# Kernel tuning notes

Measured on AMD Instinct MI355X. Metric: run time of the kernel, lower is better.

## Reference

```python
import jax, jax.numpy as jnp
from jax import lax

D_MODEL = 1024
BATCH = 8
SEQ = 4096
DEPTH = 4

GRID_W = 64
CTX_LEN = 256
HEAD_DIM = 64
A_HEADS = 6
A_W = A_HEADS * HEAD_DIM
W_LORA = 64
A_LORA = 64
G_LORA = 128
A_COLS = 3 * A_W + W_LORA + A_LORA + G_LORA
B_GROUPS = 4
B_W = B_GROUPS * HEAD_DIM
CHUNK = 128
B_COLS = 2 * B_W
C_HEADS = 6
C_KV_HEADS = 2
C_GROUP = C_HEADS // C_KV_HEADS
C_W = C_HEADS * HEAD_DIM
C_KV_W = C_KV_HEADS * HEAD_DIM
C_COLS = C_W + 2 * C_KV_W
Q_BLOCK = 128
ROPE_THETA = 10000.0
ROPE_PAIRS = HEAD_DIM // 4
MIX_W = A_W + B_W + C_W
IN_COLS = A_COLS + B_COLS + C_COLS
D_FF = -(-8 * D_MODEL // (3 * 256)) * 256
NORM_EPS = 1e-6
GN_EPS = 64e-5


def rmsnorm(x, g):
    xf = x.astype(jnp.float32)
    y = xf * lax.rsqrt(jnp.mean(xf * xf, axis=-1, keepdims=True) + NORM_EPS)
    return (y * g.astype(jnp.float32)).astype(x.dtype)


def modulate(h, shift, scale):
    return h * (1 + scale) + shift


def swiglu(h, w1, w2):
    gate, up = jnp.split(h @ w1, 2, axis=-1)
    return (jax.nn.silu(gate) * up) @ w2


def short_conv3(z, w):
    zp = jnp.pad(z, ((0, 0), (1, 1), (0, 0)))
    return zp[:, :-2] * w[0] + zp[:, 1:-1] * w[1] + zp[:, 2:] * w[2]


def rope1d(x, ang):
    half = x.shape[-1] // 2
    cos = jnp.cos(ang).astype(x.dtype)
    sin = jnp.sin(ang).astype(x.dtype)
    x1, x2 = x[..., :half], x[..., half:]
    return jnp.concatenate([x1 * cos - x2 * sin, x2 * cos + x1 * sin], axis=-1)


def rope2d(x, ang_row, ang_col):
    half = HEAD_DIM // 2
    return jnp.concatenate([rope1d(x[..., :half], ang_row[None, :, None, :]),
                            rope1d(x[..., half:], ang_col[None, :, None, :])], axis=-1)


def heads(t):
    return t.reshape(t.shape[:-1] + (t.shape[-1] // HEAD_DIM, HEAD_DIM))


def rwkv_prepare(zA, conv, w0, w_up, a0, a_up, g_up, k_k, k_a):
    zA = short_conv3(zA, conv)
    r, k, v, wd, ad, gd = jnp.split(
        zA, [A_W, 2 * A_W, 3 * A_W, 3 * A_W + W_LORA, 3 * A_W + W_LORA + A_LORA], axis=-1)
    w_pre = (w0[:, None, None, :] + jnp.einsum('btr,drc->dbtc', jnp.tanh(wd), w_up)).astype(jnp.float32)
    decay = jnp.exp(-jnp.exp(-jax.nn.softplus(-w_pre) - 0.5))
    a = jax.nn.sigmoid(a0[:, None, None, :] + jnp.einsum('btr,drc->dbtc', ad, a_up))
    g = jax.nn.sigmoid(gd) @ g_up
    kk = heads(k * k_k).astype(jnp.float32)
    kk = kk / jnp.maximum(jnp.sqrt(jnp.sum(kk * kk, axis=-1, keepdims=True)), 1e-12)
    k_dir = k[None] * (1 + (a - 1) * k_a)
    return heads(r), heads(decay), heads(k_dir), heads(v), kk, heads(a), g


def _two_dirs(fwd, bwd):
    return jnp.moveaxis(jnp.stack([fwd, jnp.flip(bwd, axis=1)]).astype(jnp.float32), 2, 0)


def rwkv_scan(r, decay, k_dir, v, kk, a, state0):
    def step(S, inp):
        r_t, w_t, k_t, v_t, kk_t, a_t = inp
        sa = jnp.einsum('dbhij,dbhj->dbhi', S, -kk_t)
        S = S * w_t[..., None, :] + sa[..., :, None] * (kk_t * a_t)[..., None, :] + v_t[..., :, None] * k_t[..., None, :]
        return S, jnp.einsum('dbhij,dbhj->dbhi', S, r_t)
    xs = (_two_dirs(r, r), _two_dirs(decay[0], decay[1]), _two_dirs(k_dir[0], k_dir[1]),
          _two_dirs(v, v), _two_dirs(kk, kk), _two_dirs(a[0], a[1]))
    S, y = lax.scan(step, state0, xs)
    y = jnp.moveaxis(y, 0, 2)
    return y[0] + jnp.flip(y[1], axis=1), S


def rwkv_output(y_sum, r, k_dir, v, g, r_k, ln_g, ln_b, dtype):
    mu = jnp.mean(y_sum, axis=-1, keepdims=True)
    var = jnp.mean(jnp.square(y_sum - mu), axis=-1, keepdims=True)
    yn = ((y_sum - mu) * lax.rsqrt(var + GN_EPS)).reshape(y_sum.shape[:2] + (A_W,))
    yn = yn * ln_g.astype(jnp.float32) + ln_b.astype(jnp.float32)
    bonus = jnp.sum((r[None] * k_dir * r_k).astype(jnp.float32), axis=(0, -1))[..., None] * v.astype(jnp.float32)
    out = (yn + bonus.reshape(yn.shape)) * g.astype(jnp.float32)
    return out.astype(dtype)


def spatial_gate(zB, norm_g, sg_w, sg_b):
    zB = jax.nn.gelu(zB)
    u, v = jnp.split(zB, 2, axis=-1)
    n_b, t = v.shape[:2]
    v = rmsnorm(v.reshape(n_b, t, B_GROUPS, HEAD_DIM), norm_g.reshape(B_GROUPS, HEAD_DIM))
    v = v.reshape(n_b, t // CHUNK, CHUNK, B_GROUPS, HEAD_DIM)
    mixed = jnp.einsum('gpq,bnqgc->bnpgc', sg_w, v) + sg_b.T[:, :, None]
    return u * mixed.reshape(n_b, t, B_W)


def _split_qkv(zC):
    q, k, v = jnp.split(zC, [C_W, C_W + C_KV_W], axis=-1)
    return heads(q), heads(k), heads(v)


def _attend(q, keys, vals):
    s = jnp.einsum('bqhgd,bkhd->bhgqk', q, keys).astype(jnp.float32) * (HEAD_DIM ** -0.5)
    p = jax.nn.softmax(s, axis=-1).astype(vals.dtype)
    return jnp.einsum('bhgqk,bkhd->bqhgd', p, vals)


def gqa_attention(zC, zCc, q_g, k_g, ang_row, ang_col, need_ctx_out):
    q, k, v = _split_qkv(zC)
    qc, kc, vc = _split_qkv(zCc)
    q = rope2d(rmsnorm(q, q_g), ang_row, ang_col)
    k = rope2d(rmsnorm(k, k_g), ang_row, ang_col)
    kc = rmsnorm(kc, k_g)
    k_all = jnp.concatenate([k, kc], axis=1)
    v_all = jnp.concatenate([v, vc], axis=1)
    n_b, t = q.shape[:2]
    qb = q.reshape(n_b, t // Q_BLOCK, Q_BLOCK, C_KV_HEADS, C_GROUP, HEAD_DIM).swapaxes(0, 1)
    o = lax.map(lambda qblk: _attend(qblk, k_all, v_all), qb)
    o = o.swapaxes(0, 1).reshape(n_b, t, C_W)
    oc = None
    if need_ctx_out:
        qc = rmsnorm(qc, q_g).reshape(qc.shape[:2] + (C_KV_HEADS, C_GROUP, HEAD_DIM))
        oc = _attend(qc, kc, vc).reshape(qc.shape[:2] + (C_W,))
    return o, oc


def hybrid_layer(x, xc, c_act, cc_act, ang_row, ang_col, need_ctx_out,
                 n1, n2, ada_w, ada_b, w_in, conv, w0, w_up, a0, a_up, g_up, k_k, k_a, r_k,
                 ln_g, ln_b, sg_norm, sg_w, sg_b, q_g, k_g, w_out, w1, w2):
    sh1, sc1, g1, sh2, sc2, g2 = jnp.split((c_act @ ada_w + ada_b)[:, None, :], 6, axis=-1)
    shc1, scc1, gc1, shc2, scc2, gc2 = jnp.split(cc_act @ ada_w + ada_b, 6, axis=-1)
    z = modulate(rmsnorm(x, n1), sh1, sc1) @ w_in
    zc = modulate(rmsnorm(xc, n1), shc1, scc1) @ w_in
    zA, zB, zC = jnp.split(z, [A_COLS, A_COLS + B_COLS], axis=-1)
    zAc, zBc, zCc = jnp.split(zc, [A_COLS, A_COLS + B_COLS], axis=-1)

    pa = (conv, w0, w_up, a0, a_up, g_up, k_k, k_a)
    rc, dc, kdc, vcc, kkc, ac, gcA = rwkv_prepare(zAc, *pa)
    state0 = jnp.zeros((2, x.shape[0], A_HEADS, HEAD_DIM, HEAD_DIM), jnp.float32)
    yc, state_ctx = rwkv_scan(rc, dc, kdc, vcc, kkc, ac, state0)
    r, d, kd, v, kk, a, gA = rwkv_prepare(zA, *pa)
    y, _ = rwkv_scan(r, d, kd, v, kk, a, state_ctx)
    oA = rwkv_output(y, r, kd, v, gA, r_k, ln_g, ln_b, x.dtype)
    oB = spatial_gate(zB, sg_norm, sg_w, sg_b)
    oC, oCc = gqa_attention(zC, zCc, q_g, k_g, ang_row, ang_col, need_ctx_out)

    x = x + g1 * (jnp.concatenate([oA, oB, oC], axis=-1) @ w_out)
    x = x + g2 * swiglu(modulate(rmsnorm(x, n2), sh2, sc2), w1, w2)
    if need_ctx_out:
        oAc = rwkv_output(yc, rc, kdc, vcc, gcA, r_k, ln_g, ln_b, xc.dtype)
        oBc = spatial_gate(zBc, sg_norm, sg_w, sg_b)
        xc = xc + gc1 * (jnp.concatenate([oAc, oBc, oCc], axis=-1) @ w_out)
        xc = xc + gc2 * swiglu(modulate(rmsnorm(xc, n2), shc2, scc2), w1, w2)
    return x, xc


def setup_inputs(seed: int = 0) -> dict:
    key = jax.random.key(seed)
    ks = jax.random.split(key, 32)
    f32 = jnp.float32

    def nrm(k, shape, scale):
        return jax.random.normal(k, shape, f32) * scale

    conv_base = jnp.array([0.25, 0.8, 0.25], f32)[None, :, None]
    return {
        "x": nrm(ks[0], (BATCH, SEQ, D_MODEL), 1.0),
        "c": nrm(ks[1], (BATCH, D_MODEL), 1.0),
        "ctx": nrm(ks[2], (BATCH, CTX_LEN, D_MODEL), 1.0),
        "c_ctx": nrm(ks[3], (D_MODEL,), 1.0),
        "norm1_g": 1.0 + nrm(ks[4], (DEPTH, D_MODEL), 0.05),
        "norm2_g": 1.0 + nrm(ks[5], (DEPTH, D_MODEL), 0.05),
        "ada_w": nrm(ks[6], (DEPTH, D_MODEL, 6 * D_MODEL), 0.5 * D_MODEL ** -0.5),
        "ada_b": nrm(ks[7], (DEPTH, 6 * D_MODEL), 0.02),
        "w_in": nrm(ks[8], (DEPTH, D_MODEL, IN_COLS), D_MODEL ** -0.5),
        "rwkv_conv": conv_base + nrm(ks[9], (DEPTH, 3, A_COLS), 0.05),
        "rwkv_w0": jax.random.uniform(ks[10], (DEPTH, 2, A_W), f32, -5.0, 0.5),
        "rwkv_w_up": nrm(ks[11], (DEPTH, 2, W_LORA, A_W), 0.5 * W_LORA ** -0.5),
        "rwkv_a0": nrm(ks[12], (DEPTH, 2, A_W), 0.5),
        "rwkv_a_up": nrm(ks[13], (DEPTH, 2, A_LORA, A_W), 0.5 * A_LORA ** -0.5),
        "rwkv_g_up": nrm(ks[14], (DEPTH, G_LORA, A_W), G_LORA ** -0.5),
        "rwkv_k_k": 0.85 + nrm(ks[15], (DEPTH, A_W), 0.05),
        "rwkv_k_a": 1.0 + nrm(ks[16], (DEPTH, A_W), 0.05),
        "rwkv_r_k": nrm(ks[17], (DEPTH, A_HEADS, HEAD_DIM), 0.1),
        "rwkv_ln_g": 1.0 + nrm(ks[18], (DEPTH, A_W), 0.05),
        "rwkv_ln_b": nrm(ks[19], (DEPTH, A_W), 0.02),
        "sg_norm_g": 1.0 + nrm(ks[20], (DEPTH, B_W), 0.05),
        "sg_w": nrm(ks[21], (DEPTH, B_GROUPS, CHUNK, CHUNK), CHUNK ** -0.5),
        "sg_b": 1.0 + nrm(ks[22], (DEPTH, B_GROUPS, CHUNK), 0.05),
        "q_norm_g": 1.0 + nrm(ks[23], (DEPTH, HEAD_DIM), 0.05),
        "k_norm_g": 1.0 + nrm(ks[24], (DEPTH, HEAD_DIM), 0.05),
        "w_out": nrm(ks[25], (DEPTH, MIX_W, D_MODEL), MIX_W ** -0.5),
        "ffn_w1": nrm(ks[26], (DEPTH, D_MODEL, 2 * D_FF), D_MODEL ** -0.5),
        "ffn_w2": nrm(ks[27], (DEPTH, D_FF, D_MODEL), D_FF ** -0.5),
        "final_norm_g": 1.0 + nrm(ks[28], (D_MODEL,), 0.05),
    }


def reference(x, c, ctx, c_ctx, norm1_g, norm2_g, ada_w, ada_b, w_in, rwkv_conv, rwkv_w0, rwkv_w_up,
              rwkv_a0, rwkv_a_up, rwkv_g_up, rwkv_k_k, rwkv_k_a, rwkv_r_k, rwkv_ln_g, rwkv_ln_b,
              sg_norm_g, sg_w, sg_b, q_norm_g, k_norm_g, w_out, ffn_w1, ffn_w2, final_norm_g):
    n_tok = x.shape[1]
    ROWS = n_tok // GRID_W
    row = jnp.repeat(jnp.arange(ROWS, dtype=jnp.float32), GRID_W)
    col = jnp.tile(jnp.arange(GRID_W, dtype=jnp.float32), ROWS)
    inv_freq = ROPE_THETA ** (-jnp.arange(ROPE_PAIRS, dtype=jnp.float32) / ROPE_PAIRS)
    ang_row = row[:, None] * inv_freq[None, :]
    ang_col = col[:, None] * inv_freq[None, :]
    c_act = jax.nn.silu(c)
    cc_act = jax.nn.silu(c_ctx)
# ... rest of the reference not shown
```

## Files before the change

kernel.hip:

```cpp
#include <hip/hip_runtime.h>
#include <hip/hip_bf16.h>
#include <hip/hip_cooperative_groups.h>
#include <cstdio>
namespace cg = cooperative_groups;

typedef __attribute__((ext_vector_type(8))) short bf16x8;
typedef __attribute__((ext_vector_type(4))) float f32x4;
typedef unsigned short u16;
typedef __attribute__((ext_vector_type(2))) float float2v;

#define DEV __device__ __forceinline__
DEV int tid_l() { int t = threadIdx.x; asm volatile("" : "+v"(t)); return t; }
DEV int bid_l() { int b = blockIdx.x; asm volatile("" : "+s"(b)); return b; }

constexpr int DM = 1024, NBATCH = 8, SEQ = 4096, DEPTH = 4, CTXL = 256;
constexpr int MC = NBATCH * CTXL;
constexpr int ML = NBATCH * SEQ;
constexpr int MT = MC + ML;
constexpr int INC = 2560, DFF = 2816;
constexpr int NMT = MT / 128;
#ifndef PROBE_MASK
#define PROBE_MASK 0
#endif
#define SCAN_REP 1
// ... 169 lines not shown
  const int gw = bid_l() * 4 + (tid >> 6), nw = gridDim.x * 4;
  const float* lat = from_input ? p.x : p.out;
  const float* cx = from_input ? p.ctx : p.xc;
  for (int r0 = row_lo + gw; r0 < MT; r0 += 4 * nw) {
    float4 v[4][4];
#pragma unroll
    for (int u = 0; u < 4; ++u) {
      const int r = r0 + u * nw;
      if (r < MT) {
        const float* src = r < MC ? cx + (size_t)r * DM : lat + (size_t)(r - MC) * DM;
#pragma unroll
        for (int i = 0; i < 4; ++i) v[u][i] = *(const float4*)(src + i * 256 + lane * 4);
      }
    }
#pragma unroll
    for (int u = 0; u < 4; ++u) {
      const int r = r0 + u * nw;
      if (r < MT) {
        const int s = r < MC ? 8 : (r - MC) >> 12;
        const float* md = p.mods + ((size_t)l * 9 + s) * 6144;
        float ss = 0.f;
#pragma unroll
        for (int i = 0; i < 4; ++i) ss += v[u][i].x * v[u][i].x + v[u][i].y * v[u][i].y + v[u][i].z * v[u][i].z + v[u][i].w * v[u][i].w;
        ss = wave_sum(ss);
        const float rstd = rsqrtf(ss * (1.f / DM) + 1e-6f);
#pragma unroll
        for (int i = 0; i < 4; ++i) {
          const int c = i * 256 + lane * 4;
          float4 gg = *(const float4*)(g + c);
          float4 sh = *(const float4*)(md + shoff + c);
          float4 sc = *(const float4*)(md + scoff + c);
          float o0 = v[u][i].x * rstd * gg.x * (1.f + sc.x) + sh.x;
          float o1 = v[u][i].y * rstd * gg.y * (1.f + sc.y) + sh.y;
          float o2 = v[u][i].z * rstd * gg.z * (1.f + sc.z) + sh.z;
          float o3 = v[u][i].w * rstd * gg.w * (1.f + sc.w) + sh.w;
          uint2 o;
          o.x = pk2(o0, o1);
          o.y = pk2(o2, o3);
          *(uint2*)(p.act + (size_t)r * DM + c) = o;
        }
      }
    }
  }
}

DEV void final_norm(const P& p) {
  const int tid = tid_l();
  const int lane = tid & 63;
  const int gw = bid_l() * 4 + (tid >> 6), nw = gridDim.x * 4;
  for (int r0 = gw; r0 < ML; r0 += 4 * nw) {
    float4 v[4][4];
#pragma unroll
    for (int u = 0; u < 4; ++u) {
      const int r = r0 + u * nw;
      if (r < ML) {
#pragma unroll
        for (int i = 0; i < 4; ++i) v[u][i] = *(const float4*)(p.out + (size_t)r * DM + i * 256 + lane * 4);
      }
    }
#pragma unroll
    for (int u = 0; u < 4; ++u) {
      const int r = r0 + u * nw;
      if (r < ML) {
        float ss = 0.f;
#pragma unroll
        for (int i = 0; i < 4; ++i) ss += v[u][i].x * v[u][i].x + v[u][i].y * v[u][i].y + v[u][i].z * v[u][i].z + v[u][i].w * v[u][i].w;
        ss = wave_sum(ss);
        const float rstd = rsqrtf(ss * (1.f / DM) + 1e-6f);
#pragma unroll
        for (int i = 0; i < 4; ++i) {
          const int c = i * 256 + lane * 4;
          float4 gg = *(const float4*)(p.fng + c);
          float4 o;
          o.x = v[u][i].x * rstd * gg.x;
          o.y = v[u][i].y * rstd * gg.y;
          o.z = v[u][i].z * rstd * gg.z;
          o.w = v[u][i].w * rstd * gg.w;
          *(float4*)(p.out + (size_t)r * DM + c) = o;
        }
      }
    }
  }
}

enum { EPI_Z = 0, EPI_RES = 1, EPI_SWIGLU = 2 };

template <int EPI>
DEV void gemm_phase(const P& p, int l, const u16* __restrict__ A, int lda, const u16* __restrict__ Bt, int K, int NT,
                           int mt_lo, int goff, char* smem, int dry = 0) {
  const int tid = tid_l(), lane = tid & 63, wid = tid >> 6, wr = wid >> 1, wc = wid & 1, l15 = lane & 15, quad = lane >> 4;
  const int nmt = NMT - mt_lo;
  const int nk = K / 64;
  const int npn = NT >> 2;
  const int npatch = (nmt >> 4) * npn;
  const int tmax = ((npatch + 7) >> 3) * 512;
#define G_MAP(T, OK, M0, N0)                                                                        \
  {                                                                                                 \
    const int xcd_ = (T)&7, sidx_ = (T) >> 3;                                                       \
    const int gp_ = (sidx_ >> 6) * 8 + xcd_;                                                        \
    OK = (T) < tmax && gp_ < npatch;                                                                \
    const int within_ = sidx_ & 63;                                                                 \
    M0 = (mt_lo + (gp_ / npn) * 16 + (within_ & 15)) * 128;                                         \
    N0 = ((gp_ % npn) * 4 + (within_ >> 4)) * 128;                                                  \
  }
  uint4 xa0, xa1, xa2, xa3, xb0, xb1, xb2, xb3, ya0, ya1, ya2, ya3, yb0, yb1, yb2, yb3;
  int t = bid_l();
  bool have;
  int m0, n0;
  G_MAP(t, have, m0, n0);
  const u16* Ag = A + (size_t)(m0 + (tid >> 3)) * lda + (tid & 7) * 8;
  const u16* Bg = Bt + (size_t)(n0 + (tid >> 3)) * K + (tid & 7) * 8;
  bool primed = false;
  while (have) {
    f32x4 acc[4][4];
#pragma unroll
    for (int i = 0; i < 4; ++i)
#pragma unroll
      for (int j = 0; j < 4; ++j) acc[i][j] = f32x4{0.f, 0.f, 0.f, 0.f};
#define G_GL(P, KT)                                                          \
    {                                                                        \
      const int k0_ = (KT)*64;                                               \
      P##a0 = *(const uint4*)(Ag + k0_);                                     \
      P##b0 = *(const uint4*)(Bg + k0_);                                     \
      P##a1 = *(const uint4*)(Ag + (size_t)32 * lda + k0_);                  \
      P##b1 = *(const uint4*)(Bg + (size_t)32 * K + k0_);                    \
      P##a2 = *(const uint4*)(Ag + (size_t)64 * lda + k0_);                  \
      P##b2 = *(const uint4*)(Bg + (size_t)64 * K + k0_);                    \
      P##a3 = *(const uint4*)(Ag + (size_t)96 * lda + k0_);                  \
      P##b3 = *(const uint4*)(Bg + (size_t)96 * K + k0_);                    \
    }
#define G_LS(P, BUF)                                                         \
    {                                                                        \
      char* Aw_ = smem + (BUF)*32768;                                        \
      *(uint4*)(Aw_ + swz((tid >> 3), tid & 7)) = P##a0;                     \
      *(uint4*)(Aw_ + 16384 + swz((tid >> 3), tid & 7)) = P##b0;             \
      *(uint4*)(Aw_ + swz((tid >> 3) + 32, tid & 7)) = P##a1;                \
      *(uint4*)(Aw_ + 16384 + swz((tid >> 3) + 32, tid & 7)) = P##b1;        \
      *(uint4*)(Aw_ + swz((tid >> 3) + 64, tid & 7)) = P##a2;                \
      *(uint4*)(Aw_ + 16384 + swz((tid >> 3) + 64, tid & 7)) = P##b2;        \
      *(uint4*)(Aw_ + swz((tid >> 3) + 96, tid & 7)) = P##a3;                \
      *(uint4*)(Aw_ + 16384 + swz((tid >> 3) + 96, tid & 7)) = P##b3;        \
    }
#define G_COMPUTE(BUF)                                                                                             \
    {                                                                                                              \
      const char* As = smem + (BUF)*32768;                                                                         \
      const char* Bs = As + 16384;                                                                                 \
      _Pragma("unroll") for (int kh = 0; kh < 2; ++kh) {                                                           \
        bf16x8 a[4], b[4];                                                                                         \
        _Pragma("unroll") for (int mi = 0; mi < 4; ++mi)                                                           \
            a[mi] = *(const bf16x8*)(As + swz(wr * 64 + mi * 16 + l15, kh * 4 + quad));                            \
        _Pragma("unroll") for (int ni = 0; ni < 4; ++ni)                                                           \
            b[ni] = *(const bf16x8*)(Bs + swz(wc * 64 + ni * 16 + l15, kh * 4 + quad));                            \
        _Pragma("unroll") for (int mi = 0; mi < 4; ++mi)                                                           \
            _Pragma("unroll") for (int ni = 0; ni < 4; ++ni) acc[mi][ni] = mfma16(a[mi], b[ni], acc[mi][ni]);      \
      }                                                                                                            \
    }
    if (!primed) {
      G_GL(x, 0);
      G_GL(y, 1);
    }
    G_LS(x, 0);
    if (2 < nk) G_GL(x, 2);
    __syncthreads();
    for (int kt = 0; kt < nk; kt += 2) {
      G_COMPUTE(0);
      G_LS(y, 1);
      if (kt + 3 < nk) G_GL(y, kt + 3);
      __syncthreads();
      G_COMPUTE(1);
      if (kt + 2 < nk) G_LS(x, 0);
      if (kt + 4 < nk) G_GL(x, kt + 4);
      __syncthreads();
    }
    const int em0 = m0, en0 = n0;
    t += gridDim.x;
    G_MAP(t, have, m0, n0);
    if (have) {
      Ag = A + (size_t)(m0 + (tid >> 3)) * lda + (tid & 7) * 8;
      Bg = Bt + (size_t)(n0 + (tid >> 3)) * K + (tid & 7) * 8;
      G_GL(x, 0);
      G_GL(y, 1);
      primed = true;
    }
    if (dry) {
      if (acc[0][0][0] == 1.2345e33f) p.bonus[0] = acc[1][1][1] + acc[2][2][2] + acc[3][3][3];
      continue;
    }
    const int cw0 = en0 + wc * 64;
    if constexpr (EPI == EPI_Z) {
      if (cw0 < 1920) {
#pragma unroll
        for (int mi = 0; mi < 4; ++mi)
#pragma unroll
          for (int j = 0; j < 4; ++j) {
            const int r = em0 + wr * 64 + mi * 16 + quad * 4 + j;
#pragma unroll
            for (int ni = 0; ni < 4; ++ni) p.z[(size_t)r * INC + cw0 + ni * 16 + l15] = f2bf(acc[mi][ni][j]);
            __builtin_amdgcn_sched_barrier(0);
          }
      } else {
        const int hh = (cw0 - 1920) >> 6;
        if (hh < 8) {
          const float* gp = (hh < 6 ? p.q_g : p.k_g) + l * 64;
          float gv[4];
#pragma unroll
          for (int ni = 0; ni < 4; ++ni) gv[ni] = gp[ni * 16 + l15];
          const float qs = hh < 6 ? 0.125f : 1.f;
#pragma unroll
          for (int mi = 0; mi < 4; ++mi)
#pragma unroll
            for (int j = 0; j < 4; ++j) {
              const int r = em0 + wr * 64 + mi * 16 + quad * 4 + j;
              float ss = 0.f;
#pragma unroll
              for (int ni = 0; ni < 4; ++ni) ss += acc[mi][ni][j] * acc[mi][ni][j];
              ss = red16_sum(ss);
              const float rstd = rsqrtf(ss * (1.f / 64.f) + 1e-6f);
              float yv[4];
#pragma unroll
              for (int ni = 0; ni < 4; ++ni) yv[ni] = acc[mi][ni][j] * rstd * gv[ni];
              if (r >= MC) {
                const int tt = (r - MC) & 4095;
                const int prow = tt >> 6, pcol = tt & 63;
                const float2 cr = *(const float2*)(p.rope + (prow * 16 + l15) * 2);
                const float2 cc = *(const float2*)(p.rope + (pcol * 16 + l15) * 2);
                float a0 = yv[0] * cr.x - yv[1] * cr.y, a1 = yv[1] * cr.x + yv[0] * cr.y;
                float a2 = yv[2] * cc.x - yv[3] * cc.y, a3 = yv[3] * cc.x + yv[2] * cc.y;
                yv[0] = a0; yv[1] = a1; yv[2] = a2; yv[3] = a3;
              }
#pragma unroll
              for (int ni = 0; ni < 4; ++ni) p.z[(size_t)r * INC + cw0 + ni * 16 + l15] = f2bf(yv[ni] * qs);
              __builtin_amdgcn_sched_barrier(0);
            }
        } else {
          const int kvh = hh - 8;
#pragma unroll
          for (int mi = 0; mi < 4; ++mi) {
            const int r0 = em0 + wr * 64 + mi * 16 + quad * 4;
#pragma unroll
            for (int ni = 0; ni < 4; ++ni) {
              const int d = ni * 16 + l15;
              uint2 o;
              o.x = pk2(acc[mi][ni][0], acc[mi][ni][1]);
              o.y = pk2(acc[mi][ni][2], acc[mi][ni][3]);
              if (r0 < MC) {
                const int b = r0 >> 8, tt = r0 & 255;
                *(uint2*)(p.vTc + ((size_t)((b * 2 + kvh) * 64 + d)) * CTXL + tt) = o;
              } else {
                const int rr = r0 - MC;
                const int b = rr >> 12, tt = rr & 4095;
                *(uint2*)(p.vTl + ((size_t)((b * 2 + kvh) * 64 + d)) * SEQ + tt) = o;
              }
            }
          }
        }
      }
    } else if constexpr (EPI == EPI_RES) {
      const int s = em0 < MC ? 8 : (em0 - MC) >> 12;
      const float* gate = p.mods + ((size_t)l * 9 + s) * 6144 + goff;
      float gv[4];
#pragma unroll
      for (int ni = 0; ni < 4; ++ni) gv[ni] = gate[cw0 + ni * 16 + l15];
#pragma unroll
      for (int mi = 0; mi < 4; ++mi)
#pragma unroll
        for (int j = 0; j < 4; ++j) {
          const int r = em0 + wr * 64 + mi * 16 + quad * 4 + j;
          const float* src;
          if (l == 0 && goff == 2048) src = r < MC ? p.ctx + (size_t)r * DM : p.x + (size_t)(r - MC) * DM;
          else src = r < MC ? p.xc + (size_t)r * DM : p.out + (size_t)(r - MC) * DM;
          float* dst = r < MC ? p.xc + (size_t)r * DM : p.out + (size_t)(r - MC) * DM;
#pragma unroll
          for (int ni = 0; ni < 4; ++ni) {
            const int c = cw0 + ni * 16 + l15;
            dst[c] = src[c] + gv[ni] * acc[mi][ni][j];
          }
          __builtin_amdgcn_sched_barrier(0);
        }
    } else {
      const int hc0 = (en0 >> 1) + wc * 32;
#pragma unroll
      for (int mi = 0; mi < 4; ++mi)
#pragma unroll
        for (int j = 0; j < 4; ++j) {
          const int r = em0 + wr * 64 + mi * 16 + quad * 4 + j;
#pragma unroll
          for (int pp = 0; pp < 2; ++pp) {
            float gt = acc[mi][2 * pp][j], up = acc[mi][2 * pp + 1][j];
            p.h[(size_t)r * DFF + hc0 + pp * 16 + l15] = f2bf(siluf_(gt) * up);
          }
          __builtin_amdgcn_sched_barrier(0);
        }
    }
  }
}
#undef G_GL
#undef G_LS
#undef G_COMPUTE
#undef G_MAP

template <int LPR>
DEV float red_lpr(float v) {
  v += dppf<0xB1>(v);
  v += dppf<0x4E>(v);
  if (LPR >= 8) v += dppf<0x141>(v);
  if (LPR >= 16) v += dppf<0x140>(v);
  return v;
}

constexpr int SCAN_LPR = 8;
constexpr int SCAN_RPB = 256 / SCAN_LPR;
constexpr int SCAN_NPART = 64 / SCAN_RPB;
constexpr int SCAN_JL = 64 / SCAN_LPR;
constexpr int SCAN_ITEMS = 96 * SCAN_NPART;

DEV float red8_sum(float v) {
  v += dppf<0xB1>(v);
  v += dppf<0x4E>(v);
  v += dppf<0x141>(v);
  return v;
}
DEV float tanh_fast(float x) {
  float e = __expf(2.f * x);
  return 1.f - 2.f * __builtin_amdgcn_rcpf(1.f + e);
}

struct ChunkPos { int len, rowbase, tlo; };
DEV ChunkPos chunk_pos(int c, int d, int b) {
  ChunkPos cp;
  const int s0 = c * 16;
  int pos0;
  if (s0 < 256) { cp.len = 256; pos0 = s0; cp.rowbase = b * 256; }
  else { cp.len = 4096; pos0 = s0 - 256; cp.rowbase = MC + b * 4096; }
  cp.tlo = d ? (cp.len - 16 - pos0) : pos0;
  return cp;
}

constexpr int SC_R = 0, SC_KD = 12288, SC_V = 24576, SC_W = 30720, SC_KA = 38912, SC_NKK = 47104;

DEV void cvt8(const uint4 u, float4& lo, float4& hi) {
  lo.x = __uint_as_float(u.x << 16); lo.y = __uint_as_float(u.x & 0xffff0000u);
  lo.z = __uint_as_float(u.y << 16); lo.w = __uint_as_float(u.y & 0xffff0000u);
  hi.x = __uint_as_float(u.z << 16); hi.y = __uint_as_float(u.z & 0xffff0000u);
  hi.z = __uint_as_float(u.w << 16); hi.w = __uint_as_float(u.w & 0xffff0000u);
}

DEV void scan_item(const P& p, int l, int item, char* smem) {
  const int tid = tid_l(), lane = tid & 63, wid = tid >> 6, l15 = lane & 15, quad = lane >> 4;
  constexpr int LPR = SCAN_LPR, RPB = SCAN_RPB, JL = SCAN_JL, NV = RPB / 8;
  const int scan = item / SCAN_NPART, part = item % SCAN_NPART;
  const int d = scan / 48, b = (scan % 48) / 6, h = scan % 6;
  const int rloc = tid / LPR, jq = tid % LPR;
  const int irow = part * RPB + rloc;
  const int j0 = jq * JL;

  const int c_ts = (tid & 127) >> 3, c_ch = tid & 7;
  const int c_col = (tid < 128 ? 0 : 384) + h * 64 + c_ch * 8;
  const int v_ts = tid / NV, v_ch = tid % NV;
  const int v_col = 768 + h * 64 + part * RPB + v_ch * 8;

  const int n2 = wid * 16 + l15;
  bf16x8 bW[2], bA[2];
  {
    const u16* wb = p.wUpT + ((size_t)(l * 2 + d) * 384 + h * 64 + n2) * 64 + quad * 8;
    const u16* ab = p.aUpT + ((size_t)(l * 2 + d) * 384 + h * 64 + n2) * 64 + quad * 8;
    bW[0] = *(const bf16x8*)(wb);
    bW[1] = *(const bf16x8*)(wb + 32);
    bA[0] = *(const bf16x8*)(ab);
    bA[1] = *(const bf16x8*)(ab + 32);
  }
  const float w0v = p.w0[(size_t)(l * 2 + d) * 384 + h * 64 + n2];
  const float a0v = p.a0[(size_t)(l * 2 + d) * 384 + h * 64 + n2];
  const float kkc = p.k_k[l * 384 + h * 64 + n2], kac = p.k_a[l * 384 + h * 64 + n2], rkc = p.r_k[l * 384 + h * 64 + n2];

  float2v S2[JL / 2];
#pragma unroll
  for (int j = 0; j < JL / 2; ++j) S2[j] = float2v{0.f, 0.f};
  uint4 g_rk, g_v;
  bf16x8 g_wd0, g_wd1, g_ad0, g_ad1;
  float g_inv[4];

#define SC_GLOAD1(CC)                                                                                  \
  {                                                                                                    \
    const ChunkPos cp_ = chunk_pos((CC), d, b);                                                        \
    g_rk = *(const uint4*)(p.z + (size_t)(cp_.rowbase + cp_.tlo + c_ts) * INC + c_col);                \
    if (tid < 16 * NV) g_v = *(const uint4*)(p.z + (size_t)(cp_.rowbase + cp_.tlo + v_ts) * INC + v_col);  \
  }
#define SC_GLOAD2(CC)                                                                                  \
  {                                                                                                    \
    const ChunkPos cp_ = chunk_pos((CC), d, b);                                                        \
    const u16* rp_ = p.z + (size_t)(cp_.rowbase + cp_.tlo + l15) * INC + 1152 + quad * 8;              \
    g_wd0 = *(const bf16x8*)(rp_);                                                                     \
    g_wd1 = *(const bf16x8*)(rp_ + 32);                                                                \
    g_ad0 = *(const bf16x8*)(rp_ + 64);                                                                \
    g_ad1 = *(const bf16x8*)(rp_ + 96);                                                                \
    _Pragma("unroll") for (int j = 0; j < 4; ++j)                                                      \
      g_inv[j] = p.invn[(size_t)(cp_.rowbase + cp_.tlo + quad * 4 + j) * 8 + h];                       \
  }
#define SC_STAGE1(CC)                                                                                  \
  {                                                                                                    \
    const int i3_ = (CC) % 3;                                                                          \
    float4 lo_, hi_;                                                                                   \
    cvt8(g_rk, lo_, hi_);                                                                              \
    float* dst_ = (float*)(smem + (tid < 128 ? SC_R : SC_KD) + i3_ * 4096) + c_ts * 64 + c_ch * 8;     \
    *(float4*)dst_ = lo_;                                                                              \
    *(float4*)(dst_ + 4) = hi_;                                                                        \
    if (tid < 16 * NV) {                                                                               \
      cvt8(g_v, lo_, hi_);                                                                             \
      float* dv_ = (float*)(smem + SC_V + i3_ * 2048) + v_ts * RPB + v_ch * 8;                         \
      *(float4*)dv_ = lo_;                                                                             \
      *(float4*)(dv_ + 4) = hi_;                                                                       \
    }                                                                                                  \
  }
#define SC_STAGE2(CC)                                                                                  \
  {                                                                                                    \
    const int i3_ = (CC) % 3, i2_ = (CC)&1;                                                            \
    const ChunkPos cp_ = chunk_pos((CC), d, b);                                                        \
    f32x4 accW = f32x4{0.f, 0.f, 0.f, 0.f}, accA = f32x4{0.f, 0.f, 0.f, 0.f};                          \
    accW = mfma16(g_wd0, bW[0], accW);                                                                 \
    accW = mfma16(g_wd1, bW[1], accW);                                                                 \
    accA = mfma16(g_ad0, bA[0], accA);                                                                 \
    accA = mfma16(g_ad1, bA[1], accA);                                                                 \
    float bon_[4];                                                                                     \
    _Pragma("unroll") for (int j = 0; j < 4; ++j) {                                                    \
      const int ts = quad * 4 + j;                                                                     \
      float* kdp = (float*)(smem + SC_KD + i3_ * 4096) + ts * 64 + n2;                                 \
      const float kv = *kdp;                                                                           \
      const float rv = *((const float*)(smem + SC_R + i3_ * 4096) + ts * 64 + n2);                     \
      const float sg = sigmoidf_(w0v + accW[j]);                                                       \
      const float wv = __expf(-0.6065306597126334f * sg);                                              \
      const float av = sigmoidf_(a0v + accA[j]);                                                       \
      const float kn = kv * kkc * g_inv[j];                                                            \
      const float kd = kv * (1.f + (av - 1.f) * kac);                                                  \
      *((float*)(smem + SC_W + i2_ * 4096) + ts * 64 + n2) = wv;                                       \
      *((float*)(smem + SC_NKK + i2_ * 4096) + ts * 64 + n2) = -kn;                                    \
      *((float*)(smem + SC_KA + i2_ * 4096) + ts * 64 + n2) = kn * av;                                 \
      *kdp = kd;                                                                                       \
      bon_[j] = rv * kd * rkc;                                                                         \
    }                                                                                                  \
    _Pragma("unroll") for (int j = 0; j < 4; ++j) bon_[j] = red16_sum(bon_[j]);                        \
    if (l15 == 0 && part == 0) {                                                                       \
      _Pragma("unroll") for (int j = 0; j < 4; ++j)                                                    \
        p.bonus[(size_t)(cp_.rowbase + cp_.tlo + quad * 4 + j) * 48 + (d * 6 + h) * 4 + wid] = bon_[j]; \
    }                                                                                                  \
  }
// ... 258 lines not shown
    for (int e = 0; e < 32; ++e) sVT[(half * 32 + e) * 136 + q] = f2bf(v[e] * rstd * gn[e]);
  }
  __syncthreads();
  f32x4 acc[2][4];
#pragma unroll
  for (int mi = 0; mi < 2; ++mi)
#pragma unroll
    for (int ni = 0; ni < 4; ++ni) acc[mi][ni] = f32x4{0.f, 0.f, 0.f, 0.f};
  const u16* Wg = p.sgW + (size_t)(l * 4 + g) * 128 * 128;
#pragma unroll
  for (int ks = 0; ks < 4; ++ks) {
    bf16x8 a[2], bb[4];
#pragma unroll
    for (int mi = 0; mi < 2; ++mi) a[mi] = *(const bf16x8*)(Wg + (size_t)(wid * 32 + mi * 16 + l15) * 128 + ks * 32 + quad * 8);
#pragma unroll
    for (int ni = 0; ni < 4; ++ni) bb[ni] = *(const bf16x8*)(sVT + (ni * 16 + l15) * 136 + ks * 32 + quad * 8);
#pragma unroll
    for (int mi = 0; mi < 2; ++mi)
#pragma unroll
      for (int ni = 0; ni < 4; ++ni) acc[mi][ni] = mfma16(a[mi], bb[ni], acc[mi][ni]);
  }
#pragma unroll
  for (int mi = 0; mi < 2; ++mi)
#pragma unroll
    for (int j = 0; j < 4; ++j) {
      const int pr = wid * 32 + mi * 16 + quad * 4 + j;
      const float bias = p.sg_b[(size_t)(l * 4 + g) * 128 + pr];
#pragma unroll
      for (int ni = 0; ni < 4; ++ni) {
        const int c = ni * 16 + l15;
        float u = geluf_(bf2f(p.z[(size_t)(m0 + pr) * INC + 1408 + g * 64 + c]));
        p.act[(size_t)(m0 + pr) * DM + 384 + g * 64 + c] = f2bf(u * (acc[mi][ni][j] + bias));
      }
    }
  __syncthreads();
}

DEV void mix_phase(const P& p, int l, char* smem, int cidx) {
  __shared__ int s_item;
  const bool last = (l == DEPTH - 1);
  const int n_attn = last ? 1536 : 1632;
  const int ck_lo = last ? 16 : 0;
  const int n_sg = (NMT - ck_lo) * 4;
  const int total = SCAN_ITEMS + n_attn + n_sg;
  const int bid = bid_l();
  bool first = bid < SCAN_ITEMS;
  for (;;) {
    int it;
    if (first) {
      it = bid;
      first = false;
    } else {
      if (tid_l() == 0) s_item = SCAN_ITEMS + atomicAdd(p.cnt + cidx, 1);
      __syncthreads();
      it = s_item;
      __syncthreads();
    }
    if (it >= total) break;
    if (it < SCAN_ITEMS) {
      int nr = SCAN_REP; asm volatile("" : "+s"(nr));
      for (int rr = 0; rr < nr; ++rr) scan_item(p, l, it, smem);
    } else if (it < SCAN_ITEMS + n_attn) {
      int nr = ATT_REP; asm volatile("" : "+s"(nr));
      for (int rr = 0; rr < nr; ++rr) { attn_item(p, it - SCAN_ITEMS, smem); __syncthreads(); }
    } else {
      int i2 = it - SCAN_ITEMS - n_attn;
      int nr = SG_REP; asm volatile("" : "+s"(nr));
      for (int rr = 0; rr < nr; ++rr) sgate_item(p, l, ck_lo + (i2 >> 2), i2 & 3, smem);
    }
  }
}

DEV void apost_phase(const P& p, int l, int mt_lo, char* smem) {
  const int tid = tid_l(), lane = tid & 63, wid = tid >> 6, l15 = lane & 15, quad = lane >> 4;
  const int nit = (NMT - mt_lo) * 6;
  for (int it = bid_l(); it < nit; it += gridDim.x) {
    const int mt = mt_lo + it / 6;
    const int hh = it % 6;
    const int m0 = mt * 128;
    bf16x8 a[2][4];
#pragma unroll
    for (int mi = 0; mi < 2; ++mi)
#pragma unroll
      for (int ks = 0; ks < 4; ++ks)
        a[mi][ks] = *(const bf16x8*)(p.z + (size_t)(m0 + wid * 32 + mi * 16 + l15) * INC + 1280 + ks * 32 + quad * 8);
    {
      f32x4 acc[2][4];
#pragma unroll
      for (int mi = 0; mi < 2; ++mi)
#pragma unroll
        for (int ni = 0; ni < 4; ++ni) acc[mi][ni] = f32x4{0.f, 0.f, 0.f, 0.f};
#pragma unroll
      for (int ks = 0; ks < 4; ++ks) {
        bf16x8 bb[4];
#pragma unroll
        for (int ni = 0; ni < 4; ++ni)
          bb[ni] = *(const bf16x8*)(p.gUpT + ((size_t)l * 384 + hh * 64 + ni * 16 + l15) * 128 + ks * 32 + quad * 8);
#pragma unroll
        for (int mi = 0; mi < 2; ++mi)
#pragma unroll
          for (int ni = 0; ni < 4; ++ni) acc[mi][ni] = mfma16(a[mi][ks], bb[ni], acc[mi][ni]);
      }
      float lg[4], lb[4];
#pragma unroll
      for (int ni = 0; ni < 4; ++ni) {
        const int c = hh * 64 + ni * 16 + l15;
        lg[ni] = p.ln_g[l * 384 + c];
        lb[ni] = p.ln_b[l * 384 + c];
      }
#pragma unroll
      for (int mi = 0; mi < 2; ++mi)
#pragma unroll
        for (int j = 0; j < 4; ++j) {
          const int r = m0 + wid * 32 + mi * 16 + quad * 4 + j;
          float ys[4], vv[4];
          float sm = 0.f;
#pragma unroll
          for (int ni = 0; ni < 4; ++ni) {
            const int c = hh * 64 + ni * 16 + l15;
            ys[ni] = p.y[(size_t)r * 384 + c] + p.y[((size_t)MT + r) * 384 + c];
            vv[ni] = bf2f(p.z[(size_t)r * INC + 768 + c]);
            sm += ys[ni];
          }
          const float4 bq0 = *(const float4*)(p.bonus + (size_t)r * 48 + hh * 4);
          const float4 bq1 = *(const float4*)(p.bonus + (size_t)r * 48 + (6 + hh) * 4);
          const float bon = (bq0.x + bq0.y) + (bq0.z + bq0.w) + (bq1.x + bq1.y) + (bq1.z + bq1.w);
          sm = red16_sum(sm);
          const float mean = sm * (1.f / 64.f);
          float vs = 0.f;
#pragma unroll
          for (int ni = 0; ni < 4; ++ni) { ys[ni] -= mean; vs += ys[ni] * ys[ni]; }
          vs = red16_sum(vs);
          const float rstd = rsqrtf(vs * (1.f / 64.f) + 64e-5f);
#pragma unroll
          for (int ni = 0; ni < 4; ++ni) {
            const int c = hh * 64 + ni * 16 + l15;
            float o = (ys[ni] * rstd * lg[ni] + lb[ni] + bon * vv[ni]) * acc[mi][ni][j];
            p.act[(size_t)r * DM + c] = f2bf(o);
          }
          __builtin_amdgcn_sched_barrier(0);
        }
    }
  }
}

DEV uint2 ld8(const u16* q) { return *(const uint2*)q; }
DEV void up4(const uint2 u, float (&f)[4]) {
  f[0] = __uint_as_float(u.x << 16); f[1] = __uint_as_float(u.x & 0xffff0000u);
  f[2] = __uint_as_float(u.y << 16); f[3] = __uint_as_float(u.y & 0xffff0000u);
}
DEV void prep_phase(const P& p, int l, cg::grid_group& grid) {
  const int tid = tid_l(), lane = tid & 63, l15 = lane & 15;
  const int nb = gridDim.x, bid = bid_l();
  const int rpb = (((MT + nb - 1) / nb) + 3) & ~3;
  const int ra = bid * rpb;
  const int rb = min(ra + rpb, MT);
  const bool active = ra < MT;
  const bool has1 = tid < 96;
  const int col0 = tid * 4, col1 = 1024 + tid * 4;
  uint2 hp0 = make_uint2(0, 0), hn0 = hp0, hp1 = hp0, hn1 = hp0;
  if (active) {
    if (ra > 0) { hp0 = ld8(p.z + (size_t)(ra - 1) * INC + col0); if (has1) hp1 = ld8(p.z + (size_t)(ra - 1) * INC + col1); }
    if (rb < MT) { hn0 = ld8(p.z + (size_t)rb * INC + col0); if (has1) hn1 = ld8(p.z + (size_t)rb * INC + col1); }
  }
  grid.sync();
  if (!active) return;
  const float* cw = p.conv + (size_t)l * 3 * 1408;
#pragma unroll 1
  for (int pass = 0; pass < 2; ++pass) {
    if (pass == 1 && !has1) break;
    const int col = pass ? col1 : col0;
    const int typ = col < 1152 ? 0 : (col < 1216 ? 1 : (col < 1280 ? 0 : 2));
    const bool isk = col >= 384 && col < 768;
    float c0[4], c1[4], c2[4], kk4[4];
#pragma unroll
    for (int e = 0; e < 4; ++e) {
      c0[e] = cw[col + e]; c1[e] = cw[1408 + col + e]; c2[e] = cw[2816 + col + e];
      kk4[e] = isk ? p.k_k[l * 384 + (col - 384) + e] : 0.f;
    }
    const int hh = isk ? (col - 384) >> 6 : 0;
    u16* zc = p.z + col;
    uint2 prev = pass ? hp1 : hp0;
    const uint2 halo_n = pass ? hn1 : hn0;
    uint2 cur = ld8(zc + (size_t)ra * INC);
    for (int r = ra; r < rb; r += 4) {
      uint2 nx[4];
#pragma unroll
      for (int q = 0; q < 4; ++q) {
        const int rr = r + 1 + q;
        nx[q] = rr < rb ? ld8(zc + (size_t)rr * INC) : halo_n;
      }
#pragma unroll
      for (int q = 0; q < 4; ++q) {
        const int rr = r + q;
        const uint2 xp = q == 0 ? prev : (q == 1 ? cur : nx[q - 2]);
        const uint2 xc = q == 0 ? cur : nx[q - 1];
        const uint2 xn = nx[q];
        const int tt = rr < MC ? (rr & 255) : ((rr - MC) & 4095);
        const int len = rr < MC ? 256 : 4096;
        const float mp = tt > 0 ? 1.f : 0.f, mn = tt < len - 1 ? 1.f : 0.f;
        float fp[4], fc[4], fn[4], o[4];
        up4(xp, fp); up4(xc, fc); up4(xn, fn);
#pragma unroll
        for (int e = 0; e < 4; ++e) {
          float v = fc[e] * c1[e] + mp * (fp[e] * c0[e]) + mn * (fn[e] * c2[e]);
          if (typ == 1) v = tanh_fast(v);
          else if (typ == 2) v = sigmoidf_(v);
          o[e] = v;
        }
        if (isk) {
          float q0 = o[0] * kk4[0], q1 = o[1] * kk4[1], q2 = o[2] * kk4[2], q3 = o[3] * kk4[3];
          float ss = red16_sum(q0 * q0 + q1 * q1 + q2 * q2 + q3 * q3);
          if (l15 == 0 && rr < rb) p.invn[(size_t)rr * 8 + hh] = 1.f / fmaxf(sqrtf(ss), 1e-12f);
        }
        if (rr < rb) *(uint2*)(zc + (size_t)rr * INC) = make_uint2(pk2(o[0], o[1]), pk2(o[2], o[3]));
      }
      prev = nx[2];
      cur = nx[3];
    }
  }
}

__global__ void __launch_bounds__(256, 2) fwd_megakernel(P p, int ph_lo, int ph_hi) {
  __shared__ __attribute__((aligned(16))) char smem[65536 - 64];
  cg::grid_group grid = cg::this_grid();
  for (int ph = ph_lo; ph < ph_hi; ++ph) {
    if (ph > ph_lo) grid.sync();
    if (ph == 0) {
      phase0(p, smem);
      if (PROBE_MASK & 256) { grid.sync(); phase0(p, smem); }
      continue;
    }
    if (ph == 1 + 8 * DEPTH) { final_norm(p); continue; }
    const int l = (ph - 1) >> 3, sub = (ph - 1) & 7;
    const bool last = (l == DEPTH - 1);
    const int mt_lo = last ? 16 : 0;
    int nrep = ((PROBE_MASK >> sub) & 1) ? 2 : 1;
    asm volatile("" : "+s"(nrep));
    for (int rep = 0; rep < nrep; ++rep) {
      if (rep) grid.sync();
      const int dry = (rep + 1 < nrep && !(PROBE_MASK & 512)) ? 1 : 0;
      if (sub == 0 || sub == 5) {
        const bool n2 = sub == 5;
        norm_phase(p, l, (n2 ? p.n2g : p.n1g) + l * DM, n2 ? 3072 : 0, n2 ? 4096 : 1024, n2 ? mt_lo * 128 : 0, !n2 && l == 0);
      } else if (sub == 1) {
        gemm_phase<EPI_Z>(p, l, p.act, DM, p.wIn + (size_t)l * 2560 * 1024, 1024, 20, 0, 0, smem, dry);
      } else if (sub == 2) {
        if (rep == 0) { prep_phase(p, l, grid); grid.sync(); }
        mix_phase(p, l, smem, l + 8 * rep);
      } else if (sub == 3) {
        apost_phase(p, l, mt_lo, smem);
      } else if (sub == 4 || sub == 7) {
        const bool g4 = sub == 7;
        gemm_phase<EPI_RES>(p, l, g4 ? p.h : p.act, g4 ? DFF : DM,
                            g4 ? p.w2t + (size_t)l * 1024 * 2816 : p.wOut + (size_t)l * 1024 * 1024, g4 ? 2816 : 1024, 8, mt_lo,
                            g4 ? 5120 : 2048, smem, dry);
      } else {
        gemm_phase<EPI_SWIGLU>(p, l, p.act, DM, p.w1t + (size_t)l * 5632 * 1024, 1024, 44, mt_lo, 0, smem, dry);
      }
    }
  }
}

extern "C" void kernel_launch(void* const* d_in, const int* in_sizes, int n_in, void* d_out, int out_size, void* d_ws,
                              size_t ws_size, hipStream_t stream) {
  static int grid_blocks = 0;
  if (!grid_blocks) {
    int dev = 0, cus = 0, per_cu = 0;
    hipGetDevice(&dev);
    hipDeviceGetAttribute(&cus, hipDeviceAttributeMultiprocessorCount, dev);
    hipOccupancyMaxActiveBlocksPerMultiprocessor(&per_cu, fwd_megakernel, 256, 0);
    if (per_cu > 2) per_cu = 2;
    if (per_cu < 1) per_cu = 1;
    grid_blocks = cus * per_cu;
  }
  P p{};
  const float* const* in = (const float* const*)d_in;
  p.x = in[0]; p.c = in[1]; p.ctx = in[2]; p.c_ctx = in[3]; p.n1g = in[4]; p.n2g = in[5]; p.ada_w = in[6]; p.ada_b = in[7];
  p.w_in = in[8]; p.conv = in[9]; p.w0 = in[10]; p.w_up = in[11]; p.a0 = in[12]; p.a_up = in[13]; p.g_up = in[14];
  p.k_k = in[15]; p.k_a = in[16]; p.r_k = in[17]; p.ln_g = in[18]; p.ln_b = in[19]; p.sgn = in[20]; p.sg_w = in[21];
  p.sg_b = in[22]; p.q_g = in[23]; p.k_g = in[24]; p.w_out = in[25]; p.w1 = in[26]; p.w2 = in[27]; p.fng = in[28];
  p.out = (float*)d_out;
  char* ws = (char*)d_ws;
  size_t off = 0;
  auto take = [&](size_t bytes) { char* r = ws + off; off += (bytes + 255) & ~(size_t)255; return r; };
  p.wIn = (u16*)take((size_t)4 * 2560 * 1024 * 2);
  p.wOut = (u16*)take((size_t)4 * 1024 * 1024 * 2);
  p.w1t = (u16*)take((size_t)4 * 5632 * 1024 * 2);
  p.w2t = (u16*)take((size_t)4 * 1024 * 2816 * 2);
  p.wUpT = (u16*)take((size_t)8 * 384 * 64 * 2);
  p.aUpT = (u16*)take((size_t)8 * 384 * 64 * 2);
  p.gUpT = (u16*)take((size_t)4 * 384 * 128 * 2);
  p.sgW = (u16*)take((size_t)16 * 128 * 128 * 2);
  p.mods = (float*)take((size_t)4 * 9 * 6144 * 4);
  p.rope = (float*)take(2048 * 4);
  p.cnt = (int*)take(256);
  p.xc = (float*)take((size_t)MC * DM * 4);
  p.act = (u16*)take((size_t)MT * DM * 2);
  p.z = (u16*)take((size_t)MT * DFF * 2);
  p.h = p.z;
  p.vTl = (u16*)take((size_t)16 * 64 * SEQ * 2);
  p.vTc = (u16*)take((size_t)16 * 64 * CTXL * 2);
  p.y = (float*)take((size_t)2 * MT * 384 * 4);
  p.bonus = (float*)take((size_t)MT * 48 * 4);
  p.invn = (float*)take((size_t)MT * 8 * 4);
  if (off > ws_size) { fprintf(stderr, "workspace too small: need %zu have %zu\n", off, ws_size); return; }
  int ph_lo = 0, ph_hi = 2 + 8 * DEPTH;
  void* args[] = {&p, &ph_lo, &ph_hi};
  hipError_t e = hipLaunchCooperativeKernel((void*)fwd_megakernel, dim3(grid_blocks), dim3(256), args, 0, stream);
  if (e != hipSuccess) fprintf(stderr, "cooperative launch failed: %s (grid %d)\n", hipGetErrorString(e), grid_blocks);
}
```

Baseline: 12.59 ms.

## Transpose MFMA operands so GEMM epilogues store vectorized rows; widen prep conv unroll

Swaps the A/B operands of the MFMA in the GEMM inner loop so each lane holds four consecutive columns of one row instead of four rows of one column. All epilogues (Z store, q/k RMSNorm+RoPE, residual, SwiGLU) are rewritten for this layout and use 8-byte bf16 or 16-byte float4 loads and stores instead of scalar per-element accesses. The q/k norm reduction becomes two cross-quad shuffles. The V-transpose epilogue now does scattered scalar stores. The prep-phase short-conv row loop is unrolled from 4 to 8 rows using a sliding window. A probe hook of repeated grid syncs is also added behind a mask bit.

```diff
diff --git a/kernel.hip b/kernel.hip
--- a/kernel.hip
+++ b/kernel.hip
@@ -345,7 +345,7 @@
         _Pragma("unroll") for (int ni = 0; ni < 4; ++ni)                                                           \
             b[ni] = *(const bf16x8*)(Bs + swz(wc * 64 + ni * 16 + l15, kh * 4 + quad));                            \
         _Pragma("unroll") for (int mi = 0; mi < 4; ++mi)                                                           \
-            _Pragma("unroll") for (int ni = 0; ni < 4; ++ni) acc[mi][ni] = mfma16(a[mi], b[ni], acc[mi][ni]);      \
+            _Pragma("unroll") for (int ni = 0; ni < 4; ++ni) acc[mi][ni] = mfma16(b[ni], a[mi], acc[mi][ni]);      \
       }                                                                                                            \
     }
     if (!primed) {
@@ -383,107 +383,120 @@
     if constexpr (EPI == EPI_Z) {
       if (cw0 < 1920) {
 #pragma unroll
-        for (int mi = 0; mi < 4; ++mi)
-#pragma unroll
-          for (int j = 0; j < 4; ++j) {
-            const int r = em0 + wr * 64 + mi * 16 + quad * 4 + j;
-#pragma unroll
-            for (int ni = 0; ni < 4; ++ni) p.z[(size_t)r * INC + cw0 + ni * 16 + l15] = f2bf(acc[mi][ni][j]);
-            __builtin_amdgcn_sched_barrier(0);
-          }
+        for (int mi = 0; mi < 4; ++mi) {
+          const int r = em0 + wr * 64 + mi * 16 + l15;
+#pragma unroll
+          for (int ni = 0; ni < 4; ++ni)
+            *(uint2*)(p.z + (size_t)r * INC + cw0 + ni * 16 + quad * 4) =
+                make_uint2(pk2(acc[mi][ni][0], acc[mi][ni][1]), pk2(acc[mi][ni][2], acc[mi][ni][3]));
+          __builtin_amdgcn_sched_barrier(0);
+        }
       } else {
         const int hh = (cw0 - 1920) >> 6;
         if (hh < 8) {
           const float* gp = (hh < 6 ? p.q_g : p.k_g) + l * 64;
-          float gv[4];
-#pragma unroll
-          for (int ni = 0; ni < 4; ++ni) gv[ni] = gp[ni * 16 + l15];
+          float4 gv[4];
+#pragma unroll
+          for (int ni = 0; ni < 4; ++ni) gv[ni] = *(const float4*)(gp + ni * 16 + quad * 4);
           const float qs = hh < 6 ? 0.125f : 1.f;
 #pragma unroll
-          for (int mi = 0; mi < 4; ++mi)
-#pragma unroll
-            for (int j = 0; j < 4; ++j) {
-              const int r = em0 + wr * 64 + mi * 16 + quad * 4 + j;
-              float ss = 0.f;
-#pragma unroll
-              for (int ni = 0; ni < 4; ++ni) ss += acc[mi][ni][j] * acc[mi][ni][j];
-              ss = red16_sum(ss);
-              const float rstd = rsqrtf(ss * (1.f / 64.f) + 1e-6f);
-              float yv[4];
-#pragma unroll
-              for (int ni = 0; ni < 4; ++ni) yv[ni] = acc[mi][ni][j] * rstd * gv[ni];
-              if (r >= MC) {
-                const int tt = (r - MC) & 4095;
-                const int prow = tt >> 6, pcol = tt & 63;
-                const float2 cr = *(const float2*)(p.rope + (prow * 16 + l15) * 2);
-                const float2 cc = *(const float2*)(p.rope + (pcol * 16 + l15) * 2);
-                float a0 = yv[0] * cr.x - yv[1] * cr.y, a1 = yv[1] * cr.x + yv[0] * cr.y;
-                float a2 = yv[2] * cc.x - yv[3] * cc.y, a3 = yv[3] * cc.x + yv[2] * cc.y;
-                yv[0] = a0; yv[1] = a1; yv[2] = a2; yv[3] = a3;
+          for (int mi = 0; mi < 4; ++mi) {
+            const int r = em0 + wr * 64 + mi * 16 + l15;
+            float ss = 0.f;
+#pragma unroll
+            for (int ni = 0; ni < 4; ++ni)
+#pragma unroll
+              for (int j = 0; j < 4; ++j) ss += acc[mi][ni][j] * acc[mi][ni][j];
+            ss += __shfl_xor(ss, 16);
+            ss += __shfl_xor(ss, 32);
+            const float rstd = rsqrtf(ss * (1.f / 64.f) + 1e-6f) ;
+            float yv[4][4];
+#pragma unroll
+            for (int ni = 0; ni < 4; ++ni) {
+              yv[ni][0] = acc[mi][ni][0] * rstd * gv[ni].x;
+              yv[ni][1] = acc[mi][ni][1] * rstd * gv[ni].y;
+              yv[ni][2] = acc[mi][ni][2] * rstd * gv[ni].z;
+              yv[ni][3] = acc[mi][ni][3] * rstd * gv[ni].w;
+            }
+            if (r >= MC) {
+              const int tt = (r - MC) & 4095;
+              const int prow = tt >> 6, pcol = tt & 63;
+              const float* rr_ = p.rope + (prow * 16 + quad * 4) * 2;
+              const float* rc_ = p.rope + (pcol * 16 + quad * 4) * 2;
+              const float4 ra = *(const float4*)rr_, rb = *(const float4*)(rr_ + 4);
+              const float4 ca = *(const float4*)rc_, cb = *(const float4*)(rc_ + 4);
+              const float cr[4] = {ra.x, ra.z, rb.x, rb.z}, sr[4] = {ra.y, ra.w, rb.y, rb.w};
+              const float cc[4] = {ca.x, ca.z, cb.x, cb.z}, sc[4] = {ca.y, ca.w, cb.y, cb.w};
+#pragma unroll
+              for (int j = 0; j < 4; ++j) {
+                const float a0 = yv[0][j] * cr[j] - yv[1][j] * sr[j], a1 = yv[1][j] * cr[j] + yv[0][j] * sr[j];
+                const float a2 = yv[2][j] * cc[j] - yv[3][j] * sc[j], a3 = yv[3][j] * cc[j] + yv[2][j] * sc[j];
+                yv[0][j] = a0; yv[1][j] = a1; yv[2][j] = a2; yv[3][j] = a3;
               }
-#pragma unroll
-              for (int ni = 0; ni < 4; ++ni) p.z[(size_t)r * INC + cw0 + ni * 16 + l15] = f2bf(yv[ni] * qs);
-              __builtin_amdgcn_sched_barrier(0);
             }
+#pragma unroll
+            for (int ni = 0; ni < 4; ++ni)
+              *(uint2*)(p.z + (size_t)r * INC + cw0 + ni * 16 + quad * 4) =
+                  make_uint2(pk2(yv[ni][0] * qs, yv[ni][1] * qs), pk2(yv[ni][2] * qs, yv[ni][3] * qs));
+            __builtin_amdgcn_sched_barrier(0);
+          }
         } else {
           const int kvh = hh - 8;
 #pragma unroll
           for (int mi = 0; mi < 4; ++mi) {
-            const int r0 = em0 + wr * 64 + mi * 16 + quad * 4;
-#pragma unroll
-            for (int ni = 0; ni < 4; ++ni) {
-              const int d = ni * 16 + l15;
-              uint2 o;
-              o.x = pk2(acc[mi][ni][0], acc[mi][ni][1]);
-              o.y = pk2(acc[mi][ni][2], acc[mi][ni][3]);
-              if (r0 < MC) {
-                const int b = r0 >> 8, tt = r0 & 255;
-                *(uint2*)(p.vTc + ((size_t)((b * 2 + kvh) * 64 + d)) * CTXL + tt) = o;
-              } else {
-                const int rr = r0 - MC;
-                const int b = rr >> 12, tt = rr & 4095;
-                *(uint2*)(p.vTl + ((size_t)((b * 2 + kvh) * 64 + d)) * SEQ + tt) = o;
-              }
-            }
+            const int r = em0 + wr * 64 + mi * 16 + l15;
+            u16* vb;
+            int vstride;
+            if (r < MC) { vb = p.vTc + ((size_t)(((r >> 8) * 2 + kvh) * 64)) * CTXL + (r & 255); vstride = CTXL; }
+            else { const int rr = r - MC; vb = p.vTl + ((size_t)(((rr >> 12) * 2 + kvh) * 64)) * SEQ + (rr & 4095); vstride = SEQ; }
+#pragma unroll
+            for (int ni = 0; ni < 4; ++ni)
+#pragma unroll
+              for (int j = 0; j < 4; ++j) vb[(size_t)(ni * 16 + quad * 4 + j) * vstride] = f2bf(acc[mi][ni][j]);
+            __builtin_amdgcn_sched_barrier(0);
           }
         }
       }
     } else if constexpr (EPI == EPI_RES) {
       const int s = em0 < MC ? 8 : (em0 - MC) >> 12;
       const float* gate = p.mods + ((size_t)l * 9 + s) * 6144 + goff;
-      float gv[4];
-#pragma unroll
-      for (int ni = 0; ni < 4; ++ni) gv[ni] = gate[cw0 + ni * 16 + l15];
-#pragma unroll
-      for (int mi = 0; mi < 4; ++mi)
-#pragma unroll
-        for (int j = 0; j < 4; ++j) {
-          const int r = em0 + wr * 64 + mi * 16 + quad * 4 + j;
-          const float* src;
-          if (l == 0 && goff == 2048) src = r < MC ? p.ctx + (size_t)r * DM : p.x + (size_t)(r - MC) * DM;
-          else src = r < MC ? p.xc + (size_t)r * DM : p.out + (size_t)(r - MC) * DM;
-          float* dst = r < MC ? p.xc + (size_t)r * DM : p.out + (size_t)(r - MC) * DM;
-#pragma unroll
-          for (int ni = 0; ni < 4; ++ni) {
-            const int c = cw0 + ni * 16 + l15;
-            dst[c] = src[c] + gv[ni] * acc[mi][ni][j];
-          }
-          __builtin_amdgcn_sched_barrier(0);
-        }
+      float4 gv[4];
+#pragma unroll
+      for (int ni = 0; ni < 4; ++ni) gv[ni] = *(const float4*)(gate + cw0 + ni * 16 + quad * 4);
+#pragma unroll
+      for (int mi = 0; mi < 4; ++mi) {
+        const int r = em0 + wr * 64 + mi * 16 + l15;
+        const float* src;
+        if (l == 0 && goff == 2048) src = r < MC ? p.ctx + (size_t)r * DM : p.x + (size_t)(r - MC) * DM;
+        else src = r < MC ? p.xc + (size_t)r * DM : p.out + (size_t)(r - MC) * DM;
+        float* dst = r < MC ? p.xc + (size_t)r * DM : p.out + (size_t)(r - MC) * DM;
+#pragma unroll
+        for (int ni = 0; ni < 4; ++ni) {
+          const int c = cw0 + ni * 16 + quad * 4;
+          const float4 xv = *(const float4*)(src + c);
+          float4 o;
+          o.x = xv.x + gv[ni].x * acc[mi][ni][0];
+          o.y = xv.y + gv[ni].y * acc[mi][ni][1];
+          o.z = xv.z + gv[ni].z * acc[mi][ni][2];
+          o.w = xv.w + gv[ni].w * acc[mi][ni][3];
+          *(float4*)(dst + c) = o;
+        }
+        __builtin_amdgcn_sched_barrier(0);
+      }
     } else {
       const int hc0 = (en0 >> 1) + wc * 32;
 #pragma unroll
-      for (int mi = 0; mi < 4; ++mi)
-#pragma unroll
-        for (int j = 0; j < 4; ++j) {
-          const int r = em0 + wr * 64 + mi * 16 + quad * 4 + j;
-#pragma unroll
-          for (int pp = 0; pp < 2; ++pp) {
-            float gt = acc[mi][2 * pp][j], up = acc[mi][2 * pp + 1][j];
-            p.h[(size_t)r * DFF + hc0 + pp * 16 + l15] = f2bf(siluf_(gt) * up);
-          }
-          __builtin_amdgcn_sched_barrier(0);
-        }
+      for (int mi = 0; mi < 4; ++mi) {
+        const int r = em0 + wr * 64 + mi * 16 + l15;
+#pragma unroll
+        for (int pp = 0; pp < 2; ++pp) {
+          float hv[4];
+#pragma unroll
+          for (int j = 0; j < 4; ++j) hv[j] = siluf_(acc[mi][2 * pp][j]) * acc[mi][2 * pp + 1][j];
+          *(uint2*)(p.h + (size_t)r * DFF + hc0 + pp * 16 + quad * 4) = make_uint2(pk2(hv[0], hv[1]), pk2(hv[2], hv[3]));
+        }
+        __builtin_amdgcn_sched_barrier(0);
+      }
     }
   }
 }
@@ -1048,7 +1061,8 @@
 DEV void prep_phase(const P& p, int l, cg::grid_group& grid) {
   const int tid = tid_l(), lane = tid & 63, l15 = lane & 15;
   const int nb = gridDim.x, bid = bid_l();
-  const int rpb = (((MT + nb - 1) / nb) + 3) & ~3;
+  constexpr int NR = 8;
+  const int rpb = (((MT + nb - 1) / nb) + NR - 1) & ~(NR - 1);
   const int ra = bid * rpb;
   const int rb = min(ra + rpb, MT);
   const bool active = ra < MT;
@@ -1079,19 +1093,19 @@
     uint2 prev = pass ? hp1 : hp0;
     const uint2 halo_n = pass ? hn1 : hn0;
     uint2 cur = ld8(zc + (size_t)ra * INC);
-    for (int r = ra; r < rb; r += 4) {
-      uint2 nx[4];
-#pragma unroll
-      for (int q = 0; q < 4; ++q) {
+    for (int r = ra; r < rb; r += NR) {
+      uint2 w[NR + 2];
+      w[0] = prev;
+      w[1] = cur;
+#pragma unroll
+      for (int q = 0; q < NR; ++q) {
         const int rr = r + 1 + q;
-        nx[q] = rr < rb ? ld8(zc + (size_t)rr * INC) : halo_n;
-      }
-#pragma unroll
-      for (int q = 0; q < 4; ++q) {
+        w[q + 2] = rr < rb ? ld8(zc + (size_t)rr * INC) : halo_n;
+      }
+#pragma unroll
+      for (int q = 0; q < NR; ++q) {
         const int rr = r + q;
-        const uint2 xp = q == 0 ? prev : (q == 1 ? cur : nx[q - 2]);
-        const uint2 xc = q == 0 ? cur : nx[q - 1];
-        const uint2 xn = nx[q];
+        const uint2 xp = w[q], xc = w[q + 1], xn = w[q + 2];
         const int tt = rr < MC ? (rr & 255) : ((rr - MC) & 4095);
         const int len = rr < MC ? 256 : 4096;
         const float mp = tt > 0 ? 1.f : 0.f, mn = tt < len - 1 ? 1.f : 0.f;
@@ -1111,8 +1125,8 @@
         }
         if (rr < rb) *(uint2*)(zc + (size_t)rr * INC) = make_uint2(pk2(o[0], o[1]), pk2(o[2], o[3]));
       }
-      prev = nx[2];
-      cur = nx[3];
+      prev = w[NR];
+      cur = w[NR + 1];
     }
   }
 }
@@ -1125,6 +1139,7 @@
     if (ph == 0) {
       phase0(p, smem);
       if (PROBE_MASK & 256) { grid.sync(); phase0(p, smem); }
+      if (PROBE_MASK & 1024) { for (int i = 0; i < 50; ++i) grid.sync(); }
       continue;
     }
     if (ph == 1 + 8 * DEPTH) { final_norm(p); continue; }
```

Measured after the change: 12.23 ms. 1.03x faster.
